# Kernel optimization log

Measured on AMD Instinct MI355X. Metric: run time of the kernel, lower is better.

Reference implementation:

```python
"""Hybrid bidirectional encoder trunk (DEPTH layers) applied to two request groups with shared weights.

Per layer:
  h = RMSNorm(x)
  one combined input projection h @ w_in -> [NA q,k,v | retention q,k,v,g | branch gate logits A,R]
  branch A: 2-D neighbourhood attention on the 64-wide token grid (8x16 clamped window, learned 2-D relative bias)
  branch R: bidirectional multi-scale retention (chunkwise recurrent, one scan per direction, per-head GroupNorm, swish gate)
  each branch projected to D_MODEL, merged by per-channel sigmoid gates from h, then one output projection; residual add
  h = RMSNorm(x); gated MLP with centred depthwise conv (width 3) between up-projection and activation; residual add
Final RMSNorm.

Inputs : x_prompt (BATCH, SEQ, D_MODEL), x_sample (DEC_BATCH, DEC_SEQ, D_MODEL), weights stacked over DEPTH.
Outputs: (y_prompt (BATCH, SEQ, D_MODEL), y_sample (DEC_BATCH, DEC_SEQ, D_MODEL)).
"""
import jax, jax.numpy as jnp
from jax import lax
import numpy as np

D_MODEL = 1024
BATCH = 16
SEQ = 4096
DEPTH = 4
DEC_BATCH = 1
DEC_SEQ = 16384

GRID_W = 64
NA_HEADS = 8
NA_HEAD_DIM = 64
NA_WIDTH = NA_HEADS * NA_HEAD_DIM
NA_WH = 8
NA_WW = 16
RET_HEADS = 4
RET_QK_DIM = 128
RET_V_DIM = 256
RET_QK_WIDTH = RET_HEADS * RET_QK_DIM
RET_V_WIDTH = RET_HEADS * RET_V_DIM
RET_CHUNK = 128
ROPE_BASE = 10000.0
D_FF = 2816
CONV_WIDTH = 3
EPS = 1e-6
SPLIT_SIZES = (NA_WIDTH, NA_WIDTH, NA_WIDTH,
               RET_QK_WIDTH, RET_QK_WIDTH, RET_V_WIDTH, RET_V_WIDTH,
               D_MODEL, D_MODEL)
D_IN = sum(SPLIT_SIZES)


def rms_norm(x, g):
    xf = x.astype(jnp.float32)
    y = xf * lax.rsqrt(jnp.mean(xf * xf, axis=-1, keepdims=True) + EPS)
    return (y * g.astype(jnp.float32)).astype(x.dtype)


def rope_tables(seq_len):
    inv_freq = ROPE_BASE ** (-jnp.arange(0, RET_QK_DIM, 2, dtype=jnp.float32) / RET_QK_DIM)
    ang = jnp.arange(seq_len, dtype=jnp.float32)[:, None] * inv_freq[None, :]
    return jnp.cos(ang)[:, None, :], jnp.sin(ang)[:, None, :]


def apply_rope(x, cos, sin):
    x1, x2 = jnp.split(x, 2, axis=-1)
    return jnp.concatenate([x1 * cos - x2 * sin, x1 * sin + x2 * cos], axis=-1)


def neighborhood_attention(q, k, v, rel_bias):
    """q,k,v: (B, S, H, dh); rel_bias: (H, 2*NA_WH-1, 2*NA_WW-1). Returns (B, S, H*dh)."""
    B, S, H, dh = q.shape
    rows = S // GRID_W
    wh = min(NA_WH, rows)
    scale = dh ** -0.5
    q = q.reshape(B, rows, GRID_W, H, dh)
    k = k.reshape(B, rows, GRID_W, H, dh)
    v = v.reshape(B, rows, GRID_W, H, dh)
    col = np.arange(GRID_W)
    col_start = np.clip(col - NA_WW // 2, 0, GRID_W - NA_WW)
    col_idx = col_start[:, None] + np.arange(NA_WW)[None, :]
    col_bias_idx = (col_idx - col[:, None]) + (NA_WW - 1)

    def one_row(r):
        rs = jnp.clip(r - wh // 2, 0, rows - wh)
        q_r = lax.dynamic_index_in_dim(q, r, axis=1, keepdims=False)
        k_band = lax.dynamic_slice_in_dim(k, rs, wh, axis=1)
        v_band = lax.dynamic_slice_in_dim(v, rs, wh, axis=1)
        k_win = k_band[:, :, col_idx]
        v_win = v_band[:, :, col_idx]
        s = jnp.einsum('bqhd,bwqchd->bhqwc', q_r, k_win).astype(jnp.float32) * scale
        row_bias_idx = (rs + jnp.arange(wh) - r) + (NA_WH - 1)
        bias = rel_bias[:, row_bias_idx[:, None, None], col_bias_idx[None, :, :]]
        s = s + jnp.transpose(bias, (0, 2, 1, 3)).astype(jnp.float32)[None]
        p = jax.nn.softmax(s.reshape(B, H, GRID_W, wh * NA_WW), axis=-1)
        p = p.reshape(B, H, GRID_W, wh, NA_WW).astype(v.dtype)
        return jnp.einsum('bhqwc,bwqchd->bqhd', p, v_win)

    out = lax.map(one_row, jnp.arange(rows))
    return jnp.transpose(out, (1, 0, 2, 3, 4)).reshape(B, S, H * dh)


def retention_scan(q, k, v, log_gamma, inclusive):
    """Chunkwise recurrent retention, one direction.
    q,k: (B,H,S,dk), v: (B,H,S,dv) float32; log_gamma: (H,). Returns (B,H,S,dv)."""
    B, H, S, dk = q.shape
    dv = v.shape[-1]
    C = RET_CHUNK
    N = S // C
    qc = jnp.transpose(q.reshape(B, H, N, C, dk), (2, 0, 1, 3, 4))
    kc = jnp.transpose(k.reshape(B, H, N, C, dk), (2, 0, 1, 3, 4))
    vc = jnp.transpose(v.reshape(B, H, N, C, dv), (2, 0, 1, 3, 4))
    idx = jnp.arange(C, dtype=jnp.float32)
    diff = idx[:, None] - idx[None, :]
    mask = diff >= 0 if inclusive else diff > 0
    lg = log_gamma[:, None, None]
    d_intra = jnp.where(mask[None], jnp.exp(jnp.maximum(diff, 0.0)[None] * lg), 0.0)
    q_decay = jnp.exp((idx + 1.0)[None, :] * log_gamma[:, None])[None, :, :, None]
    k_decay = jnp.exp((C - 1.0 - idx)[None, :] * log_gamma[:, None])[None, :, :, None]
    chunk_decay = jnp.exp(C * log_gamma)[None, :, None, None]

    def step(state, inp):
        q_i, k_i, v_i = inp
        intra = jnp.einsum('bhid,bhjd->bhij', q_i, k_i) * d_intra[None]
        o = jnp.einsum('bhij,bhjv->bhiv', intra, v_i) + \
            jnp.einsum('bhid,bhdv->bhiv', q_i * q_decay, state)
        state = state * chunk_decay + jnp.einsum('bhjd,bhjv->bhdv', k_i * k_decay, v_i)
        return state, o

    state0 = jnp.zeros((B, H, dk, dv), jnp.float32)
    _, o = lax.scan(step, state0, (qc, kc, vc))
    return jnp.transpose(o, (1, 2, 0, 3, 4)).reshape(B, H, S, dv)


def bidirectional_retention(q, k, v, lg_fwd, lg_bwd):
    """q,k: (B,S,H,dk), v: (B,S,H,dv) float32 -> (B,H,S,dv).
    Decay matrix: gamma_f^(n-m) for m<=n, gamma_b^(m-n) for m>n."""
    q = jnp.transpose(q, (0, 2, 1, 3))
    k = jnp.transpose(k, (0, 2, 1, 3))
    v = jnp.transpose(v, (0, 2, 1, 3))
    fwd = retention_scan(q, k, v, lg_fwd, True)
    bwd = retention_scan(q[:, :, ::-1], k[:, :, ::-1], v[:, :, ::-1], lg_bwd, False)[:, :, ::-1]
    return fwd + bwd


def head_group_norm(o, g):
    mu = jnp.mean(o, axis=-1, keepdims=True)
    var = jnp.mean(jnp.square(o - mu), axis=-1, keepdims=True)
    y = (o - mu) * lax.rsqrt(var + EPS)
    B, H, S, dv = o.shape
    y = jnp.transpose(y, (0, 2, 1, 3)).reshape(B, S, H * dv)
    return y * g.astype(jnp.float32)


def centred_depthwise_conv(u, w):
    up = jnp.pad(u, ((0, 0), (1, 1), (0, 0)))
    return up[:, :-2] * w[0] + up[:, 1:-1] * w[1] + up[:, 2:] * w[2]


def trunk(x, norm_mix_g, w_in, na_rel_bias, ret_decay_fwd, ret_decay_bwd, ret_norm_g,
          w_branch_attn, w_branch_ret, w_out, norm_ffn_g, w_up, ffn_conv_w, w_down, norm_final_g):
    B, S, _ = x.shape
    cos, sin = rope_tables(S)
    split_at = np.cumsum(SPLIT_SIZES)[:-1].tolist()
    for l in range(DEPTH):
        h = rms_norm(x, norm_mix_g[l])
        proj = h @ w_in[l]
        na_q, na_k, na_v, r_q, r_k, r_v, r_g, gate_a, gate_r = jnp.split(proj, split_at, axis=-1)
        a = neighborhood_attention(na_q.reshape(B, S, NA_HEADS, NA_HEAD_DIM),
                                   na_k.reshape(B, S, NA_HEADS, NA_HEAD_DIM),
                                   na_v.reshape(B, S, NA_HEADS, NA_HEAD_DIM),
                                   na_rel_bias[l])
        rq = apply_rope(r_q.astype(jnp.float32).reshape(B, S, RET_HEADS, RET_QK_DIM), cos, sin)
        rk = apply_rope(r_k.astype(jnp.float32).reshape(B, S, RET_HEADS, RET_QK_DIM), cos, sin) * (RET_QK_DIM ** -0.5)
        rv = r_v.astype(jnp.float32).reshape(B, S, RET_HEADS, RET_V_DIM)
        ro = bidirectional_retention(rq, rk, rv,
                                     jax.nn.log_sigmoid(ret_decay_fwd[l].astype(jnp.float32)),
                                     jax.nn.log_sigmoid(ret_decay_bwd[l].astype(jnp.float32)))
        ro = (jax.nn.silu(r_g.astype(jnp.float32)) * head_group_norm(ro, ret_norm_g[l])).astype(x.dtype)
        y_a = a @ w_branch_attn[l]
        y_r = ro @ w_branch_ret[l]
        mixed = jax.nn.sigmoid(gate_a) * y_a + jax.nn.sigmoid(gate_r) * y_r
        x = x + mixed @ w_out[l]
        h = rms_norm(x, norm_ffn_g[l])
        u = centred_depthwise_conv(h @ w_up[l], ffn_conv_w[l])
        gate, val = jnp.split(u, 2, axis=-1)
        x = x + (jax.nn.gelu(gate) * val) @ w_down[l]
    return rms_norm(x, norm_final_g)


def setup_inputs(seed: int = 0) -> dict:
    key = jax.random.key(seed)
    ks = jax.random.split(key, 16)
    f32 = jnp.float32

    def nrm(k, shape, scale):
        return jax.random.normal(k, shape, f32) * scale

    base_decay = jnp.log(2.0 ** (5.0 + jnp.arange(RET_HEADS, dtype=f32)) - 1.0)
    return {
        "x_prompt": nrm(ks[0], (BATCH, SEQ, D_MODEL), 1.0),
        "x_sample": nrm(ks[1], (DEC_BATCH, DEC_SEQ, D_MODEL), 1.0),
        "norm_mix_g": 1.0 + nrm(ks[2], (DEPTH, D_MODEL), 0.02),
        "w_in": nrm(ks[3], (DEPTH, D_MODEL, D_IN), D_MODEL ** -0.5),
        "na_rel_bias": nrm(ks[4], (DEPTH, NA_HEADS, 2 * NA_WH - 1, 2 * NA_WW - 1), 0.1),
        "ret_decay_fwd": base_decay[None, :] + nrm(ks[5], (DEPTH, RET_HEADS), 0.1),
        "ret_decay_bwd": base_decay[None, :] + nrm(ks[6], (DEPTH, RET_HEADS), 0.1),
        "ret_norm_g": 1.0 + nrm(ks[7], (DEPTH, RET_V_WIDTH), 0.02),
        "w_branch_attn": nrm(ks[8], (DEPTH, NA_WIDTH, D_MODEL), NA_WIDTH ** -0.5),
        "w_branch_ret": nrm(ks[9], (DEPTH, RET_V_WIDTH, D_MODEL), RET_V_WIDTH ** -0.5),
        "w_out": nrm(ks[10], (DEPTH, D_MODEL, D_MODEL), D_MODEL ** -0.5),
        "norm_ffn_g": 1.0 + nrm(ks[11], (DEPTH, D_MODEL), 0.02),
        "w_up": nrm(ks[12], (DEPTH, D_MODEL, 2 * D_FF), D_MODEL ** -0.5),
        "ffn_conv_w": nrm(ks[13], (DEPTH, CONV_WIDTH, 2 * D_FF), CONV_WIDTH ** -0.5),
        "w_down": nrm(ks[14], (DEPTH, D_FF, D_MODEL), D_FF ** -0.5),
        "norm_final_g": 1.0 + nrm(ks[15], (D_MODEL,), 0.02),
    }


def reference(x_prompt, x_sample, norm_mix_g, w_in, na_rel_bias, ret_decay_fwd, ret_decay_bwd,
              ret_norm_g, w_branch_attn, w_branch_ret, w_out, norm_ffn_g, w_up, ffn_conv_w,
              w_down, norm_final_g):
    y_prompt = trunk(x_prompt, norm_mix_g, w_in, na_rel_bias, ret_decay_fwd, ret_decay_bwd, ret_norm_g,
                     w_branch_attn, w_branch_ret, w_out, norm_ffn_g, w_up, ffn_conv_w, w_down, norm_final_g)
    y_sample = trunk(x_sample, norm_mix_g, w_in, na_rel_bias, ret_decay_fwd, ret_decay_bwd, ret_norm_g,
                     w_branch_attn, w_branch_ret, w_out, norm_ffn_g, w_up, ffn_conv_w, w_down, norm_final_g)
    return (y_prompt, y_sample)
```

## Files before the change

### kernel.hip

```cpp
#include <hip/hip_runtime.h>
#include <hip/hip_cooperative_groups.h>
#include <cstdio>
namespace cg = cooperative_groups;

#define LAS __attribute__((address_space(3)))
typedef unsigned short bf16_t;
typedef short bf16x8 __attribute__((ext_vector_type(8)));
typedef short bf16x4 __attribute__((ext_vector_type(4)));
typedef float f32x4 __attribute__((ext_vector_type(4)));
typedef float f32x16 __attribute__((ext_vector_type(16)));
typedef unsigned u32x4 __attribute__((ext_vector_type(4)));
typedef unsigned u32x2 __attribute__((ext_vector_type(2)));

constexpr int D = 1024, MG = 16384, NPROJ = 5120, NPT = 2048, DFF = 2816, DFF2 = 5632, DEPTH = 4, NGROUPS = 5, DIN = 6656;
constexpr float EPS = 1e-6f;
constexpr int NTHREADS = 512;
constexpr int LDS_RSTD_OFF = 131072 + 1024;
constexpr int LDS_BYTES = 131072 + 1024 + 8192;

constexpr size_t WS_CTL = 0;
constexpr size_t WS_LG2 = 32768;
constexpr size_t WS_ROWSS1 = 262144;
constexpr size_t WS_ROWSS2 = WS_ROWSS1 + (size_t)MG * 16 * 4;
constexpr size_t WS_COSN = WS_ROWSS2 + (size_t)MG * 16 * 4;
constexpr size_t TAB_BYTES = (size_t)16384 * 64 * 4;
constexpr size_t WS_SINN = WS_COSN + TAB_BYTES;
constexpr size_t WS_COST = WS_SINN + TAB_BYTES;
constexpr size_t WS_SINT = WS_COST + TAB_BYTES;
constexpr size_t WS_W = WS_SINT + TAB_BYTES;
constexpr size_t W_IN_OFF = 0;
constexpr size_t W_A_OFF = W_IN_OFF + (size_t)7168 * 1024 * 2;
constexpr size_t W_R_OFF = W_A_OFF + (size_t)1024 * 512 * 2;
constexpr size_t W_O_OFF = W_R_OFF + (size_t)1024 * 1024 * 2;
constexpr size_t W_UP_OFF = W_O_OFF + (size_t)1024 * 1024 * 2;
constexpr size_t W_D_OFF = W_UP_OFF + (size_t)5632 * 1024 * 2;
constexpr size_t W_LAYER = W_D_OFF + (size_t)1024 * 2816 * 2;
constexpr size_t WS_XB = WS_W + W_LAYER * DEPTH;
constexpr size_t WS_PROJ = WS_XB + (size_t)MG * D * 2;
constexpr size_t WS_PROJT = WS_PROJ + (size_t)MG * NPROJ * 2;
constexpr size_t WS_A = WS_PROJT + (size_t)NPT * MG * 2;
constexpr size_t WS_RO = WS_A + (size_t)MG * 512 * 2;
constexpr size_t WS_TMP = WS_RO + (size_t)MG * D * 2;
constexpr size_t WS_MIXED = WS_TMP + (size_t)MG * D * 2;
constexpr size_t WS_STLOC = WS_MIXED + (size_t)MG * D * 2;
constexpr size_t WS_ST = WS_STLOC + (size_t)128 * 4 * 2 * 32768 * 4;
constexpr size_t WS_END = WS_ST + (size_t)128 * 4 * 2 * 32768 * 2;
static_assert((size_t)MG * DFF2 * 2 <= (size_t)MG * NPROJ * 2 + (size_t)NPT * MG * 2, "u must fit over proj+projT");
static_assert((size_t)MG * DFF * 2 <= (size_t)128 * 4 * 2 * 32768 * 4, "act must fit over STloc");
static_assert(WS_END <= ((size_t)1 << 30), "workspace over 1 GiB");

struct Params {
    const float* x_prompt; const float* x_sample; const float* norm_mix_g; const float* w_in; const float* na_rel_bias;
    const float* dec_f; const float* dec_b; const float* ret_norm_g; const float* w_ba; const float* w_br; const float* w_out;
    const float* norm_ffn_g; const float* w_up; const float* conv_w; const float* w_down; const float* norm_final_g;
    float* out; unsigned char* ws;
};

typedef __bf16 bf16v2_t __attribute__((ext_vector_type(2)));
typedef float f32v2_t __attribute__((ext_vector_type(2)));
__device__ __forceinline__ unsigned cvt_pk_bf16(float lo, float hi) { const f32v2_t v = {lo, hi}; const bf16v2_t r = __builtin_convertvector(v, bf16v2_t); return __builtin_bit_cast(unsigned, r); }
__device__ __forceinline__ float bf_lo(unsigned w) { return __uint_as_float(w << 16); }
__device__ __forceinline__ float bf_hi(unsigned w) { return __uint_as_float(w & 0xffff0000u); }
__device__ __forceinline__ float bf2f(bf16_t b) { return __uint_as_float(((unsigned)b) << 16); }
__device__ __forceinline__ float sigmoidf_(float x) { return __builtin_amdgcn_rcpf(1.0f + __expf(-x)); }
__device__ __forceinline__ void unpack8(const u32x4 w, float* f) { f[0] = bf_lo(w.x); f[1] = bf_hi(w.x); f[2] = bf_lo(w.y); f[3] = bf_hi(w.y); f[4] = bf_lo(w.z); f[5] = bf_hi(w.z); f[6] = bf_lo(w.w); f[7] = bf_hi(w.w); }
__device__ __forceinline__ u32x4 pack8(const float* f) { u32x4 w; w.x = cvt_pk_bf16(f[0], f[1]); w.y = cvt_pk_bf16(f[2], f[3]); w.z = cvt_pk_bf16(f[4], f[5]); w.w = cvt_pk_bf16(f[6], f[7]); return w; }
__device__ __forceinline__ f32x16 mfma32(bf16x8 a, bf16x8 b, f32x16 c) { return __builtin_amdgcn_mfma_f32_32x32x16_bf16(a, b, c, 0, 0, 0); }
__device__ __forceinline__ int otid() { int t = threadIdx.x; asm volatile("" : "+v"(t)); return t; }
__device__ __forceinline__ int ogrid() { int g = gridDim.x; asm volatile("" : "+s"(g)); return g; }
__device__ __forceinline__ f32x16 zero16() { return (f32x16){0.f, 0.f, 0.f, 0.f, 0.f, 0.f, 0.f, 0.f, 0.f, 0.f, 0.f, 0.f, 0.f, 0.f, 0.f, 0.f}; }
__device__ __forceinline__ float sum16(const float* p) { const f32x4 a = *(const f32x4*)p, b = *(const f32x4*)(p + 4), c = *(const f32x4*)(p + 8), d = *(const f32x4*)(p + 12); const f32x4 t = (a + b) + (c + d); return (t[0] + t[1]) + (t[2] + t[3]); }
__device__ __forceinline__ float shx(float v, int m, int lane) { return __int_as_float(__builtin_amdgcn_ds_bpermute((lane ^ m) << 2, __float_as_int(v))); }
__device__ __forceinline__ float wave_sum(float v, int lane) { v += shx(v, 32, lane); v += shx(v, 16, lane); v += shx(v, 8, lane); v += shx(v, 4, lane); v += shx(v, 2, lane); v += shx(v, 1, lane); return v; }

namespace pg8 {
constexpr int BM = 256, BK = 64, HALF = 128, HTB = HALF * BK * 2, STAGE_BYTES = 8 * HTB, NXCD = 8, WGM = 8;
__host__ __device__ __forceinline__ int lds_byte(int r, int c) { const int st = (r >> 4) * 2 + (c >> 5), rr = r & 15, cc = c & 31, ob = rr * 64 + cc * 2; return st * 1024 + (ob ^ (((ob >> 9) & 1) << 5)); }
__host__ __device__ __forceinline__ void stage_rc(int b, int& R, int& C) { const int st = b / 1024, sb = b % 1024, swz = sb ^ (((sb >> 9) & 1) << 5); R = (st >> 1) * 16 + swz / 64; C = (st & 1) * 32 + (swz % 64) / 2; }
__host__ __device__ __forceinline__ int perm32(int rho) { const int n = rho >> 4, i = rho & 15; return 8 * (i >> 2) + 4 * n + (i & 3); }
struct Unit { int pm, pn, idx; };
struct Gemm { const bf16_t* A; const bf16_t* Bt; int M, N, K; };
struct StaticOrder {
    int nM, nN, nwg, G, c;
    __host__ __device__ void init(int M, int N, int G_, int c_) { nM = M / BM; nN = N / BM; nwg = nM * nN; G = G_; c = c_; }
    __host__ __device__ bool next(int i, Unit& u) const {
        const long L = (long)i * G + c; if (L >= nwg) return false;
        int wgid = (int)L; { const int q = nwg / NXCD, r = nwg % NXCD, xcd = wgid % NXCD, off = wgid / NXCD; wgid = (xcd < r ? xcd * (q + 1) : r * (q + 1) + (xcd - r) * q) + off; }
        const int nig = WGM * nN, gid = wgid / nig, fm = gid * WGM, gsz = (nM - fm) < WGM ? (nM - fm) : WGM;
        u.pm = fm + ((wgid % nig) % gsz); u.pn = (wgid % nig) / gsz; return true;
    }
    __device__ __forceinline__ void a_ready(const Unit&) const {}
    __device__ __forceinline__ void done(const Unit&) const {}
};

template <class Epi, class Sched>
__device__ __forceinline__ void gemm_phase(LAS unsigned char* lds, const Gemm g, const Sched& S, const Epi& E) {
    const int tid = otid(), wid = __builtin_amdgcn_readfirstlane(tid >> 6), lane = tid & 63, wr = wid >> 2, wc = wid & 3, fr = lane & 15, fq = lane >> 4;
    const int K = g.K, nt = K / BK;
    unsigned voffA[2], voffB[2];
#pragma unroll
    for (int i = 0; i < 2; ++i) { int R, C; stage_rc(tid * 16 + i * 8192, R, C); const int Rb = Epi::PERM ? ((R & ~31) + perm32(R & 31)) : R;
        voffA[i] = (unsigned)(R * K + C) * 2u; voffB[i] = (unsigned)(Rb * K + C) * 2u; }
    const size_t kstep = (size_t)(BK * 2);
    const size_t hstep = (size_t)HALF * K * 2;
    const size_t tstep = 2 * hstep;
    const unsigned ldsw = (unsigned)wid * 1024u;
    const int aoff = lds_byte(wr * 64 + fr, fq * 8), boff = lds_byte(wc * 32 + fr, fq * 8);
#define PG8_SA(b, h) (((b) * 2 + (h)) * HTB)
#define PG8_SB(b, h) ((4 + (b) * 2 + (h)) * HTB)
#define PG8_STAGE(bufoff, gbase, voff) do { _Pragma("unroll") for (int _i = 0; _i < 2; ++_i) \
        __builtin_amdgcn_global_load_lds((const unsigned*)((const char*)(gbase) + (voff)[_i]), (LAS unsigned*)(lds + (bufoff) + ldsw + _i * 8192), 16, 0, 0); } while (0)
#define PG8_LDA(dst, b, h) do { _Pragma("unroll") for (int m = 0; m < 4; ++m) _Pragma("unroll") for (int k = 0; k < 2; ++k) dst[m][k] = *(const LAS bf16x8*)(lds + PG8_SA(b, h) + aoff + m * 2048 + k * 1024); } while (0)
#define PG8_LDB(dst, b, h) do { _Pragma("unroll") for (int n = 0; n < 2; ++n) _Pragma("unroll") for (int k = 0; k < 2; ++k) dst[n][k] = *(const LAS bf16x8*)(lds + PG8_SB(b, h) + boff + n * 2048 + k * 1024); } while (0)
#define PG8_MMA(ai, bj, At, Bt) do { __builtin_amdgcn_s_setprio(1); _Pragma("unroll") for (int m = 0; m < 4; ++m) _Pragma("unroll") for (int n = 0; n < 2; ++n) _Pragma("unroll") for (int k = 0; k < 2; ++k) \
        acc[ai][bj][m][n] = __builtin_amdgcn_mfma_f32_16x16x32_bf16(Bt[n][k], At[m][k], acc[ai][bj][m][n], 0, 0, 0); __builtin_amdgcn_s_setprio(0); } while (0)
#define PG8_WAIT_V(n) asm volatile("s_waitcnt vmcnt(" #n ")" ::: "memory")
#define PG8_WAIT_L(n) asm volatile("s_waitcnt lgkmcnt(" #n ")" ::: "memory")
#define PG8_BAR __builtin_amdgcn_s_barrier()
#define PG8_SCHED __builtin_amdgcn_sched_barrier(0)
    Unit cur, nxt; int ui = 0;
    if (!S.next(0, cur)) return;
    cur.idx = 0;
    f32x4 acc[2][2][4][2];
#pragma unroll
    for (int a = 0; a < 2; ++a)
#pragma unroll
        for (int b = 0; b < 2; ++b)
#pragma unroll
            for (int m = 0; m < 4; ++m)
#pragma unroll
                for (int n = 0; n < 2; ++n) acc[a][b][m][n] = (f32x4){0.f, 0.f, 0.f, 0.f};
    bf16x8 At[4][2], B0[2][2], B1[2][2];
    const char* cA = (const char*)g.A + (size_t)cur.pm * tstep; const char* cB = (const char*)g.Bt + (size_t)cur.pn * tstep;
    S.a_ready(cur);
    PG8_STAGE(PG8_SB(0, 0), cB, voffB); PG8_STAGE(PG8_SA(0, 0), cA, voffA); PG8_STAGE(PG8_SB(0, 1), cB + hstep, voffB); PG8_STAGE(PG8_SA(0, 1), cA + hstep, voffA);
    if (wr == 1) PG8_BAR;
    PG8_WAIT_V(4); PG8_BAR;
    PG8_STAGE(PG8_SB(1, 0), cB + kstep, voffB); PG8_STAGE(PG8_SA(1, 0), cA + kstep, voffA); PG8_STAGE(PG8_SB(1, 1), cB + hstep + kstep, voffB);
    PG8_WAIT_V(6); PG8_BAR;
    for (;;) {
        const bool has_next = S.next(ui + 1, nxt); nxt.idx = ui + 1;
        const char* nA = has_next ? (const char*)g.A + (size_t)nxt.pm * tstep : cA; const char* nB = has_next ? (const char*)g.Bt + (size_t)nxt.pn * tstep : cB;
        for (int t = 0; t < nt; t += 2) {
            const bool last = (t == nt - 2);
            const char* a1 = cA + (size_t)(t + 1) * kstep;
            const char* a2 = last ? nA : cA + (size_t)(t + 2) * kstep; const char* b2 = last ? nB : cB + (size_t)(t + 2) * kstep;
            const char* a3 = a2 + kstep; const char* b3 = b2 + kstep;
            if (last && has_next) S.a_ready(nxt);
            if constexpr (Epi::MID > 0) { if (t == Epi::MID) E.mid(acc, cur, wr, wc, fr, fq); }
            PG8_LDB(B0, 0, 0); PG8_SCHED; PG8_LDA(At, 0, 0); PG8_STAGE(PG8_SA(1, 1), a1 + hstep, voffA);
            PG8_WAIT_L(8); PG8_BAR; PG8_WAIT_L(0); PG8_MMA(0, 0, At, B0); PG8_BAR; PG8_SCHED;
            PG8_LDB(B1, 0, 1); PG8_STAGE(PG8_SB(0, 0), b2, voffB);
            PG8_BAR; PG8_WAIT_L(0); PG8_MMA(0, 1, At, B1); PG8_BAR;
            PG8_LDA(At, 0, 1); PG8_STAGE(PG8_SA(0, 0), a2, voffA);
            PG8_BAR; PG8_WAIT_L(0); PG8_MMA(1, 0, At, B0); PG8_BAR; PG8_SCHED;
            PG8_STAGE(PG8_SB(0, 1), b2 + hstep, voffB);
            PG8_WAIT_V(6); PG8_BAR; PG8_MMA(1, 1, At, B1); PG8_BAR;
            PG8_LDB(B0, 1, 0); PG8_SCHED; PG8_LDA(At, 1, 0); PG8_STAGE(PG8_SA(0, 1), a2 + hstep, voffA);
            PG8_WAIT_L(8); PG8_BAR; PG8_WAIT_L(0); PG8_MMA(0, 0, At, B0); PG8_BAR; PG8_SCHED;
            PG8_LDB(B1, 1, 1); PG8_STAGE(PG8_SB(1, 0), b3, voffB);
            PG8_BAR; PG8_WAIT_L(0); PG8_MMA(0, 1, At, B1); PG8_BAR;
            PG8_LDA(At, 1, 1); PG8_STAGE(PG8_SA(1, 0), a3, voffA);
            PG8_BAR; PG8_WAIT_L(0); PG8_MMA(1, 0, At, B0); PG8_BAR; PG8_SCHED;
            PG8_STAGE(PG8_SB(1, 1), b3 + hstep, voffB);
            PG8_WAIT_V(6); PG8_BAR; PG8_MMA(1, 1, At, B1); PG8_BAR;
// ... 41 lines not shown
                    *(u32x4*)(rowp + bj * HALF) = w; } }
    }
};
struct EpiColScale {
    static constexpr bool PERM = true; static constexpr int MID = 0;
    bf16_t* O; int ldc; const LAS float* rl;
    __device__ __forceinline__ void operator()(const f32x4 (&acc)[2][2][4][2], const Unit& u, int wr, int wc, int fr, int fq) const {
        const int row0 = u.pm * BM + wr * 64 + fr, col0 = u.pn * BM + wc * 32 + 8 * fq;
        f32x4 sc[2][2];
#pragma unroll
        for (int bj = 0; bj < 2; ++bj)
#pragma unroll
            for (int n = 0; n < 2; ++n) sc[bj][n] = *(const LAS f32x4*)(rl + u.idx * 256 + wc * 32 + 8 * fq + bj * HALF + 4 * n);
#pragma unroll
        for (int ai = 0; ai < 2; ++ai)
#pragma unroll
            for (int m = 0; m < 4; ++m) { const int row = row0 + ai * HALF + m * 16; bf16_t* rowp = O + (size_t)row * ldc + col0;
#pragma unroll
                for (int bj = 0; bj < 2; ++bj) { const f32x4 v0 = acc[ai][bj][m][0] * sc[bj][0], v1 = acc[ai][bj][m][1] * sc[bj][1];
                    u32x4 w; w.x = cvt_pk_bf16(v0[0], v0[1]); w.y = cvt_pk_bf16(v0[2], v0[3]); w.z = cvt_pk_bf16(v1[0], v1[1]); w.w = cvt_pk_bf16(v1[2], v1[3]);
                    *(u32x4*)(rowp + bj * HALF) = w; } }
    }
};
struct EpiGate {
    static constexpr bool PERM = true; static constexpr int MID = 0;
    const bf16_t* gate; const bf16_t* addsrc; bf16_t* O;
    __device__ __forceinline__ void operator()(const f32x4 (&acc)[2][2][4][2], const Unit& u, int wr, int wc, int fr, int fq) const {
        const int row0 = u.pm * BM + wr * 64 + fr, col0 = u.pn * BM + wc * 32 + 8 * fq;
#pragma unroll
        for (int ai = 0; ai < 2; ++ai)
#pragma unroll
            for (int m = 0; m < 4; ++m) { const int row = row0 + ai * HALF + m * 16;
#pragma unroll
                for (int bj = 0; bj < 2; ++bj) { const int col = col0 + bj * HALF;
                    float gf[8], r[8]; unpack8(*(const u32x4*)(gate + (size_t)row * NPROJ + col), gf);
                    const f32x4 v0 = acc[ai][bj][m][0], v1 = acc[ai][bj][m][1];
#pragma unroll
                    for (int j = 0; j < 4; ++j) { r[j] = v0[j] * sigmoidf_(gf[j]); r[4 + j] = v1[j] * sigmoidf_(gf[4 + j]); }
                    if (addsrc) { float af[8]; unpack8(*(const u32x4*)(addsrc + (size_t)row * D + col), af);
#pragma unroll
                        for (int j = 0; j < 8; ++j) r[j] += af[j]; }
                    *(u32x4*)(O + (size_t)row * D + col) = pack8(r); } }
    }
};
struct EpiMerge {
    static constexpr bool PERM = true; static constexpr int MID = 8;
// ... 33 lines not shown
    __device__ __forceinline__ void operator()(const f32x4 (&acc)[2][2][4][2], const Unit& u, int wr, int wc, int fr, int fq) const {
        const int row0 = u.pm * BM + wr * 64 + fr, col0 = u.pn * BM + wc * 32 + 8 * fq;
#pragma unroll
        for (int ai = 0; ai < 2; ++ai)
#pragma unroll
            for (int m = 0; m < 4; ++m) { const int row = row0 + ai * HALF + m * 16; float ss = 0.f;
#pragma unroll
                for (int bj = 0; bj < 2; ++bj) { const size_t off = (size_t)row * D + col0 + bj * HALF;
                    float b[8], r[8]; unpack8(*(const u32x4*)(xb + off), b);
                    const f32x4 v0 = acc[ai][bj][m][0], v1 = acc[ai][bj][m][1];
#pragma unroll
                    for (int j = 0; j < 4; ++j) { b[j] += v0[j]; b[4 + j] += v1[j]; }
                    const u32x4 w = pack8(b);
                    *(u32x4*)(xb + off) = w;
                    unpack8(w, r);
#pragma unroll
                    for (int j = 0; j < 8; ++j) ss += r[j] * r[j]; }
                { const int ln = fr + 16 * fq; ss += shx(ss, 16, ln); ss += shx(ss, 32, ln); }
                if (fq == 0) rowss[(size_t)row * 16 + u.pn * 4 + wc] = ss; }
    }
};
}

template <class Sched> __device__ __forceinline__ void fill_rstd(LAS float* rl, const float* rowss, const Sched& S, bool by_col) {
    const int tid = otid();
    for (int e = tid; e < 8 * 256; e += NTHREADS) { pg8::Unit u; const int i = e >> 8;
        if (S.next(i, u)) { const int r = (by_col ? u.pn : u.pm) * 256 + (e & 255); rl[e] = rsqrtf(sum16(rowss + (size_t)r * 16) * (1.0f / 1024.0f) + EPS); } }
    __syncthreads();
}

__device__ __forceinline__ int win_srccol(int nd) {
    if (nd < 1024) return nd;
    if (nd < 1536) return 1536 + (nd - 1024);
    if (nd < 2048) return 2048 + (nd - 1536);
    if (nd < 3072) return 3584 + (nd - 2048);
    if (nd < 4096) return 4608 + (nd - 3072);
    if (nd < 5120) return 5632 + (nd - 4096);
    nd -= 5120;
    if (nd < 512) return 1024 + nd;
    if (nd < 1024) return 2048 + (nd - 512);
    return 2560 + (nd - 1024);
}
__device__ __forceinline__ void conv_tile(const float* __restrict__ src, int ld_src, int k0, int nsrc0, bf16_t* dst, int ldd, int ndst0, const float* gsc, LAS float* tile, int kdst0 = 0) {
    const int t = otid();
#pragma unroll
    for (int i = 0; i < 2; ++i) { const int r = (t >> 4) + 32 * i, c = (t & 15) * 4;
        const float4 v = *(const float4*)(src + (size_t)(k0 + r) * ld_src + nsrc0 + c);
        const float s = gsc ? gsc[k0 + r] : 1.0f;
        tile[r * 65 + c] = v.x * s; tile[r * 65 + c + 1] = v.y * s; tile[r * 65 + c + 2] = v.z * s; tile[r * 65 + c + 3] = v.w * s; }
    __syncthreads();
// ... 38 lines not shown
    for (int row = blockIdx.x * 8 + (tid >> 6); row < MG; row += nw) {
        const float4* p = (const float4*)(xin + (size_t)row * D); float ss = 0.f;
#pragma unroll
        for (int i = 0; i < 4; ++i) { const float4 v = p[lane + 64 * i];
            u32x2 w; w.x = cvt_pk_bf16(v.x, v.y); w.y = cvt_pk_bf16(v.z, v.w); *(u32x2*)(xb + (size_t)row * D + (lane + 64 * i) * 4) = w;
            const float a0 = bf_lo(w.x), a1 = bf_hi(w.x), a2 = bf_lo(w.y), a3 = bf_hi(w.y); ss += a0 * a0 + a1 * a1 + a2 * a2 + a3 * a3; }
        ss = wave_sum(ss, lane);
        if (lane < 16) rowss1[(size_t)row * 16 + lane] = lane == 0 ? ss : 0.f;
    }
}
__device__ __forceinline__ void phase_final(const bf16_t* __restrict__ xb, float* xo, const float* rowss1, const float* __restrict__ gfin) {
    const int tid = otid(), lane = tid & 63, nw = ogrid() * 8;
    for (int row = blockIdx.x * 8 + (tid >> 6); row < MG; row += nw) {
        const float rs = rsqrtf(sum16(rowss1 + (size_t)row * 16) * (1.0f / 1024.0f) + EPS);
#pragma unroll
        for (int i = 0; i < 2; ++i) { const int c8 = (lane + 64 * i) * 8; float x[8]; unpack8(*(const u32x4*)(xb + (size_t)row * D + c8), x);
            const f32x4 g0 = *(const f32x4*)(gfin + c8), g1 = *(const f32x4*)(gfin + c8 + 4);
            *(f32x4*)(xo + (size_t)row * D + c8) = (f32x4){x[0] * rs * g0[0], x[1] * rs * g0[1], x[2] * rs * g0[2], x[3] * rs * g0[3]};
            *(f32x4*)(xo + (size_t)row * D + c8 + 4) = (f32x4){x[4] * rs * g1[0], x[5] * rs * g1[1], x[6] * rs * g1[2], x[7] * rs * g1[3]}; }
    }
}
__device__ __forceinline__ float gelu_tanh(float x) { const float t = fmaf(x * x, -0.10294324f, -2.30220819f);
    return x * __builtin_amdgcn_rcpf(1.0f + __builtin_amdgcn_exp2f(x * t)); }
__device__ __forceinline__ void phase_convact(const bf16_t* __restrict__ u, bf16_t* act, const float* __restrict__ cw  , int seqlen, float* rowss2) {
    const int gt = blockIdx.x * NTHREADS + otid(), nth = ogrid() * NTHREADS;
    for (int id = gt; id < 2048 * 352; id += nth) {
        const int tb = id / 352, c = (id % 352) * 8, t0 = tb * 8;
        const u32x4 z = (u32x4){0u, 0u, 0u, 0u};
        u32x4 g[10], v[10];
        const bool has_prev = (t0 & (seqlen - 1)) != 0, has_next = ((t0 + 8) & (seqlen - 1)) != 0;
#pragma unroll
        for (int r = 0; r < 10; ++r) { const bool ok = (r == 0) ? has_prev : ((r == 9) ? has_next : true);
            g[r] = z; v[r] = z;
            if (ok) { g[r] = *(const u32x4*)(u + (size_t)(t0 - 1 + r) * DFF2 + c); v[r] = *(const u32x4*)(u + (size_t)(t0 - 1 + r) * DFF2 + DFF + c); } }
        float wg[3][8], wv[3][8];
#pragma unroll
        for (int k = 0; k < 3; ++k) {
            const f32x4 a0 = *(const f32x4*)(cw + k * DFF2 + c), a1 = *(const f32x4*)(cw + k * DFF2 + c + 4);
            const f32x4 b0 = *(const f32x4*)(cw + k * DFF2 + DFF + c), b1 = *(const f32x4*)(cw + k * DFF2 + DFF + c + 4);
#pragma unroll
            for (int j = 0; j < 4; ++j) { wg[k][j] = a0[j]; wg[k][4 + j] = a1[j]; wv[k][j] = b0[j]; wv[k][4 + j] = b1[j]; } }
#pragma unroll
        for (int i = 0; i < 8; ++i) {
            float a[8], b[8], cc[8], r[8], gg[8], vv[8];
            unpack8(g[i], a); unpack8(g[i + 1], b); unpack8(g[i + 2], cc);
#pragma unroll
            for (int j = 0; j < 8; ++j) gg[j] = a[j] * wg[0][j] + b[j] * wg[1][j] + cc[j] * wg[2][j];
            unpack8(v[i], a); unpack8(v[i + 1], b); unpack8(v[i + 2], cc);
#pragma unroll
// ... 330 lines not shown
            asm volatile("s_waitcnt vmcnt(0)" ::: "memory");
        }
    }
    __syncthreads();
}

__device__ __forceinline__ unsigned char* opq(unsigned char* p) { asm volatile("" : "+s"(p)); return p; }
#define WSP(T, off) ((T*)(opq(P.ws) + (off)))
#define XBAR() do { XcdBarrier _b; _b.bar = (unsigned*)(opq(P.ws) + WS_CTL); _b.x = (unsigned)__builtin_amdgcn_readfirstlane((int)xb_xcc_id()); _b.st = (volatile LAS unsigned*)(lds + 131072); xcd_barrier(_b); } while (0)
__global__ void __launch_bounds__(NTHREADS, 2) fwd_megakernel(Params P) {
    extern __shared__ __attribute__((aligned(16))) unsigned char lds_raw[];
    LAS unsigned char* lds = (LAS unsigned char*)lds_raw;
    cg::grid_group grid = cg::this_grid();
    const int G = ogrid(), bid = blockIdx.x;
    volatile LAS unsigned* xst = (volatile LAS unsigned*)(lds + 131072);
    if (threadIdx.x < 4) xst[threadIdx.x] = 0u;
    __syncthreads();
    (void)xcd_barrier_post((unsigned*)(P.ws + WS_CTL), xst);

    phase_prologue(P, lds);
    grid.sync();
    XBAR();

    for (int grp = 0; grp < NGROUPS; ++grp) {
        const float* xin = grp < 4 ? P.x_prompt + (size_t)grp * MG * D : P.x_sample;
        float* xo = P.out + (size_t)grp * MG * D;
        const int seqlen = grp < 4 ? 4096 : 16384;
        phase_init(xin, WSP(bf16_t, WS_XB), WSP(float, WS_ROWSS1), WSP(float, WS_ROWSS2));
        XBAR();
        for (int l = 0; l < DEPTH; ++l) {
            const size_t wl = WS_W + (size_t)l * W_LAYER;
            { pg8::Gemm g{WSP(bf16_t, WS_XB), WSP(const bf16_t, wl + W_IN_OFF), MG, NPROJ, D}; pg8::StaticOrder S; S.init(MG, NPROJ, G, bid);
              LAS float* rl = (LAS float*)(lds + LDS_RSTD_OFF); fill_rstd(rl, WSP(float, WS_ROWSS1), S, false);
              pg8::EpiRowScale E{WSP(bf16_t, WS_PROJ), NPROJ, rl}; pg8::gemm_phase(lds, g, S, E); }
            { pg8::Gemm g{WSP(const bf16_t, wl + W_IN_OFF + (size_t)NPROJ * D * 2), WSP(bf16_t, WS_XB), NPT, MG, D}; pg8::StaticOrder S; S.init(NPT, MG, G, bid);
              LAS float* rl = (LAS float*)(lds + LDS_RSTD_OFF); fill_rstd(rl, WSP(float, WS_ROWSS1), S, true);
              pg8::EpiColScale E{WSP(bf16_t, WS_PROJT), MG, rl}; pg8::gemm_phase(lds, g, S, E); }
            XBAR();
            { { const int tid = otid(), wv = __builtin_amdgcn_readfirstlane(tid >> 6), ln = tid & 63;
                for (int it = bid * 8 + wv; it < 2048; it += G * 8) na_item(WSP(bf16_t, WS_PROJ), WSP(bf16_t, WS_PROJT), WSP(bf16_t, WS_A), P.na_rel_bias + (size_t)l * 8 * 465, it, seqlen, lds, wv, ln);
                __syncthreads(); }
              for (int it = bid; it < 512; it += G) { const int h = it & 3;
                  const float* tab = WSP(const float, WS_LG2) + (l * 4 + h) * 2; const float lgf2 = tab[0], lgb2 = tab[1];
                  r1_item(WSP(bf16_t, WS_PROJT), WSP(bf16_t, WS_STLOC), WSP(float, WS_COST), WSP(float, WS_SINT), lgf2, lgb2, it, seqlen, lds); } }
            XBAR();
            phase_scan(WSP(bf16_t, WS_STLOC), WSP(bf16_t, WS_ST), P.dec_f + l * 4, P.dec_b + l * 4, seqlen);
            XBAR();
            for (int it = bid; it < 512; it += G) { const int h = it & 3;
                const float* tab = WSP(const float, WS_LG2) + (l * 4 + h) * 2; const float lgf2 = tab[0], lgb2 = tab[1];
                r3_item(WSP(bf16_t, WS_PROJ), WSP(bf16_t, WS_PROJT), WSP(bf16_t, WS_ST), WSP(bf16_t, WS_A), WSP(float, WS_COSN), WSP(float, WS_SINN), P.ret_norm_g + (size_t)l * 1024, lgf2, lgb2, it, seqlen, lds); }
            XBAR();
            { pg8::Gemm g{WSP(bf16_t, WS_A), WSP(const bf16_t, wl + W_A_OFF), MG, D, 1536}; pg8::StaticOrder S; S.init(MG, D, G, bid);
              pg8::EpiMerge E{WSP(bf16_t, WS_PROJ) + 3072, WSP(bf16_t, WS_PROJ) + 4096, WSP(bf16_t, WS_MIXED)}; pg8::gemm_phase(lds, g, S, E); }
            XBAR();
            { pg8::Gemm g{WSP(bf16_t, WS_MIXED), WSP(const bf16_t, wl + W_O_OFF), MG, D, D}; pg8::StaticOrder S; S.init(MG, D, G, bid);
              pg8::EpiResid E{WSP(bf16_t, WS_XB), WSP(float, WS_ROWSS2)}; pg8::gemm_phase(lds, g, S, E); }
            XBAR();
            { pg8::Gemm g{WSP(bf16_t, WS_XB), WSP(const bf16_t, wl + W_UP_OFF), MG, DFF2, D}; pg8::StaticOrder S; S.init(MG, DFF2, G, bid);
              LAS float* rl = (LAS float*)(lds + LDS_RSTD_OFF); fill_rstd(rl, WSP(float, WS_ROWSS2), S, false);
              pg8::EpiRowScale E{WSP(bf16_t, WS_PROJ), DFF2, rl}; pg8::gemm_phase(lds, g, S, E); }
            XBAR();
            phase_convact(WSP(bf16_t, WS_PROJ), WSP(bf16_t, WS_STLOC), P.conv_w + (size_t)l * 3 * DFF2, seqlen, WSP(float, WS_ROWSS2));
            XBAR();
            { pg8::Gemm g{WSP(bf16_t, WS_STLOC), WSP(const bf16_t, wl + W_D_OFF), MG, D, DFF}; pg8::StaticOrder S; S.init(MG, D, G, bid);
              pg8::EpiResid E{WSP(bf16_t, WS_XB), WSP(float, WS_ROWSS1)}; pg8::gemm_phase(lds, g, S, E); }
            XBAR();
        }
        phase_final(WSP(bf16_t, WS_XB), xo, WSP(float, WS_ROWSS1), P.norm_final_g);
        XBAR();
    }
}

extern "C" void kernel_launch(void* const* d_in, const int* in_sizes, int n_in, void* d_out, int out_size, void* d_ws, size_t ws_size, hipStream_t stream) {
    static int grid_blocks = 0;
    if (grid_blocks == 0) {
        if (n_in != 16 || ws_size < WS_END) { fprintf(stderr, "kernel_launch: unexpected n_in %d or ws_size %zu (< %zu)\n", n_in, ws_size, (size_t)WS_END); grid_blocks = -1; return; }
        int dev = 0, cus = 0, per_cu = 0;
        hipGetDevice(&dev);
        hipDeviceGetAttribute(&cus, hipDeviceAttributeMultiprocessorCount, dev);
        if (hipFuncSetAttribute((const void*)fwd_megakernel, hipFuncAttributeMaxDynamicSharedMemorySize, LDS_BYTES) != hipSuccess) { fprintf(stderr, "kernel_launch: hipFuncSetAttribute failed\n"); grid_blocks = -1; return; }
        hipOccupancyMaxActiveBlocksPerMultiprocessor(&per_cu, (const void*)fwd_megakernel, NTHREADS, LDS_BYTES);
        if (per_cu < 1) { fprintf(stderr, "kernel_launch: occupancy query says %d blocks per CU\n", per_cu); per_cu = 1; }
        (void)hipGetLastError();
        grid_blocks = cus;
    }
    if (grid_blocks < 0) return;
    if (hipMemsetAsync((char*)d_ws + WS_CTL, 0, 16384, stream) != hipSuccess) { fprintf(stderr, "kernel_launch: memset of barrier words failed\n"); return; }
    Params p{};
    p.x_prompt = (const float*)d_in[0]; p.x_sample = (const float*)d_in[1]; p.norm_mix_g = (const float*)d_in[2]; p.w_in = (const float*)d_in[3]; p.na_rel_bias = (const float*)d_in[4];
    p.dec_f = (const float*)d_in[5]; p.dec_b = (const float*)d_in[6]; p.ret_norm_g = (const float*)d_in[7]; p.w_ba = (const float*)d_in[8]; p.w_br = (const float*)d_in[9]; p.w_out = (const float*)d_in[10];
    p.norm_ffn_g = (const float*)d_in[11]; p.w_up = (const float*)d_in[12]; p.conv_w = (const float*)d_in[13]; p.w_down = (const float*)d_in[14]; p.norm_final_g = (const float*)d_in[15];
// ... 6 lines not shown
```

Before: 18.63 ms.

## Pair request groups for FFN GEMMs and merge both input-projection GEMMs into one phase

Groups are processed two at a time, with M=32768 rows, in the FFN up-GEMM, conv/activation and down-GEMM phases. The mixing branch still runs per group. The normal and transposed input projections now share one scheduled GEMM phase through a combined order and epilogue, which removes one grid barrier and the tail idle time between them. The larger FFN phases aim to fill the CUs better and cut the number of grid barriers. The cost is a larger workspace and LDS footprint, plus more complex scheduling state.

Result: no change. 18.31 ms (-1.7%).

```diff
diff --git a/kernel.hip b/kernel.hip
--- a/kernel.hip
+++ b/kernel.hip
@@ -16,13 +16,13 @@
 constexpr float EPS = 1e-6f;
 constexpr int NTHREADS = 512;
 constexpr int LDS_RSTD_OFF = 131072 + 1024;
-constexpr int LDS_BYTES = 131072 + 1024 + 8192;
+constexpr int LDS_BYTES = 131072 + 1024 + 12288;
 
 constexpr size_t WS_CTL = 0;
 constexpr size_t WS_LG2 = 32768;
 constexpr size_t WS_ROWSS1 = 262144;
-constexpr size_t WS_ROWSS2 = WS_ROWSS1 + (size_t)MG * 16 * 4;
-constexpr size_t WS_COSN = WS_ROWSS2 + (size_t)MG * 16 * 4;
+constexpr size_t WS_ROWSS2 = WS_ROWSS1 + (size_t)2 * MG * 16 * 4;
+constexpr size_t WS_COSN = WS_ROWSS2 + (size_t)2 * MG * 16 * 4;
 constexpr size_t TAB_BYTES = (size_t)16384 * 64 * 4;
 constexpr size_t WS_SINN = WS_COSN + TAB_BYTES;
 constexpr size_t WS_COST = WS_SINN + TAB_BYTES;
@@ -36,17 +36,18 @@
 constexpr size_t W_D_OFF = W_UP_OFF + (size_t)5632 * 1024 * 2;
 constexpr size_t W_LAYER = W_D_OFF + (size_t)1024 * 2816 * 2;
 constexpr size_t WS_XB = WS_W + W_LAYER * DEPTH;
-constexpr size_t WS_PROJ = WS_XB + (size_t)MG * D * 2;
+constexpr size_t WS_S = WS_XB + (size_t)2 * MG * D * 2;
+constexpr size_t WS_PROJ = WS_S;
 constexpr size_t WS_PROJT = WS_PROJ + (size_t)MG * NPROJ * 2;
 constexpr size_t WS_A = WS_PROJT + (size_t)NPT * MG * 2;
-constexpr size_t WS_RO = WS_A + (size_t)MG * 512 * 2;
-constexpr size_t WS_TMP = WS_RO + (size_t)MG * D * 2;
-constexpr size_t WS_MIXED = WS_TMP + (size_t)MG * D * 2;
+constexpr size_t WS_MIXED = WS_A + (size_t)MG * 1536 * 2;
 constexpr size_t WS_STLOC = WS_MIXED + (size_t)MG * D * 2;
-constexpr size_t WS_ST = WS_STLOC + (size_t)128 * 4 * 2 * 32768 * 4;
-constexpr size_t WS_END = WS_ST + (size_t)128 * 4 * 2 * 32768 * 2;
-static_assert((size_t)MG * DFF2 * 2 <= (size_t)MG * NPROJ * 2 + (size_t)NPT * MG * 2, "u must fit over proj+projT");
-static_assert((size_t)MG * DFF * 2 <= (size_t)128 * 4 * 2 * 32768 * 4, "act must fit over STloc");
+constexpr size_t WS_ST = WS_STLOC + (size_t)128 * 4 * 2 * 32768 * 2;
+constexpr size_t WS_MIX_END = WS_ST + (size_t)128 * 4 * 2 * 32768 * 2;
+constexpr size_t WS_U = WS_S;
+constexpr size_t WS_ACT = WS_U + (size_t)2 * MG * DFF2 * 2;
+constexpr size_t WS_FFN_END = WS_ACT + (size_t)2 * MG * DFF * 2;
+constexpr size_t WS_END = WS_MIX_END > WS_FFN_END ? WS_MIX_END : WS_FFN_END;
 static_assert(WS_END <= ((size_t)1 << 30), "workspace over 1 GiB");
 
 struct Params {
@@ -78,19 +79,32 @@
 __host__ __device__ __forceinline__ int lds_byte(int r, int c) { const int st = (r >> 4) * 2 + (c >> 5), rr = r & 15, cc = c & 31, ob = rr * 64 + cc * 2; return st * 1024 + (ob ^ (((ob >> 9) & 1) << 5)); }
 __host__ __device__ __forceinline__ void stage_rc(int b, int& R, int& C) { const int st = b / 1024, sb = b % 1024, swz = sb ^ (((sb >> 9) & 1) << 5); R = (st >> 1) * 16 + swz / 64; C = (st & 1) * 32 + (swz % 64) / 2; }
 __host__ __device__ __forceinline__ int perm32(int rho) { const int n = rho >> 4, i = rho & 15; return 8 * (i >> 2) + 4 * n + (i & 3); }
-struct Unit { int pm, pn, idx; };
+struct Unit { int pm, pn, idx, kind; };
 struct Gemm { const bf16_t* A; const bf16_t* Bt; int M, N, K; };
 struct StaticOrder {
     int nM, nN, nwg, G, c;
     __host__ __device__ void init(int M, int N, int G_, int c_) { nM = M / BM; nN = N / BM; nwg = nM * nN; G = G_; c = c_; }
-    __host__ __device__ bool next(int i, Unit& u) const {
-        const long L = (long)i * G + c; if (L >= nwg) return false;
+    __host__ __device__ bool next(int i, Unit& u) const { return at((long)i * G + c, u); }
+    __host__ __device__ bool at(long L, Unit& u) const {
+        if (L >= nwg) return false;
+        u.kind = 0;
         int wgid = (int)L; { const int q = nwg / NXCD, r = nwg % NXCD, xcd = wgid % NXCD, off = wgid / NXCD; wgid = (xcd < r ? xcd * (q + 1) : r * (q + 1) + (xcd - r) * q) + off; }
         const int nig = WGM * nN, gid = wgid / nig, fm = gid * WGM, gsz = (nM - fm) < WGM ? (nM - fm) : WGM;
         u.pm = fm + ((wgid % nig) % gsz); u.pn = (wgid % nig) / gsz; return true;
     }
     __device__ __forceinline__ void a_ready(const Unit&) const {}
     __device__ __forceinline__ void done(const Unit&) const {}
+    __device__ __forceinline__ const char* abase(const Gemm& g, const Unit& u, size_t tstep) const { return (const char*)g.A + (size_t)u.pm * tstep; }
+    __device__ __forceinline__ const char* bbase(const Gemm& g, const Unit& u, size_t tstep) const { return (const char*)g.Bt + (size_t)u.pn * tstep; }
+};
+struct P1Order {
+    StaticOrder s0, s1; int G, c; const bf16_t* wt2;
+    __device__ void init(int G_, int c_, const bf16_t* wt2_) { s0.init(MG, NPROJ, G_, c_); s1.init(NPT, MG, G_, c_); G = G_; c = c_; wt2 = wt2_; }
+    __device__ bool next(int i, Unit& u) const { const long L = (long)i * G + c; if (L < 1280) return s0.at(L, u); if (!s1.at(L - 1280, u)) return false; u.kind = 1; return true; }
+    __device__ __forceinline__ void a_ready(const Unit&) const {}
+    __device__ __forceinline__ void done(const Unit&) const {}
+    __device__ __forceinline__ const char* abase(const Gemm& g, const Unit& u, size_t tstep) const { return (u.kind ? (const char*)wt2 : (const char*)g.A) + (size_t)u.pm * tstep; }
+    __device__ __forceinline__ const char* bbase(const Gemm& g, const Unit& u, size_t tstep) const { return (u.kind ? (const char*)g.A : (const char*)g.Bt) + (size_t)u.pn * tstep; }
 };
 
 template <class Epi, class Sched>
@@ -131,7 +145,7 @@
 #pragma unroll
                 for (int n = 0; n < 2; ++n) acc[a][b][m][n] = (f32x4){0.f, 0.f, 0.f, 0.f};
     bf16x8 At[4][2], B0[2][2], B1[2][2];
-    const char* cA = (const char*)g.A + (size_t)cur.pm * tstep; const char* cB = (const char*)g.Bt + (size_t)cur.pn * tstep;
+    const char* cA = S.abase(g, cur, tstep); const char* cB = S.bbase(g, cur, tstep);
     S.a_ready(cur);
     PG8_STAGE(PG8_SB(0, 0), cB, voffB); PG8_STAGE(PG8_SA(0, 0), cA, voffA); PG8_STAGE(PG8_SB(0, 1), cB + hstep, voffB); PG8_STAGE(PG8_SA(0, 1), cA + hstep, voffA);
     if (wr == 1) PG8_BAR;
@@ -140,7 +154,7 @@
     PG8_WAIT_V(6); PG8_BAR;
     for (;;) {
         const bool has_next = S.next(ui + 1, nxt); nxt.idx = ui + 1;
-        const char* nA = has_next ? (const char*)g.A + (size_t)nxt.pm * tstep : cA; const char* nB = has_next ? (const char*)g.Bt + (size_t)nxt.pn * tstep : cB;
+        const char* nA = has_next ? S.abase(g, nxt, tstep) : cA; const char* nB = has_next ? S.bbase(g, nxt, tstep) : cB;
         for (int t = 0; t < nt; t += 2) {
             const bool last = (t == nt - 2);
             const char* a1 = cA + (size_t)(t + 1) * kstep;
@@ -228,6 +242,11 @@
                     *(u32x4*)(rowp + bj * HALF) = w; } }
     }
 };
+struct EpiP1 {
+    static constexpr bool PERM = true; static constexpr int MID = 0;
+    EpiRowScale e0; EpiColScale e1;
+    __device__ __forceinline__ void operator()(const f32x4 (&acc)[2][2][4][2], const Unit& u, int wr, int wc, int fr, int fq) const { if (u.kind == 0) e0(acc, u, wr, wc, fr, fq); else e1(acc, u, wr, wc, fr, fq); }
+};
 struct EpiGate {
     static constexpr bool PERM = true; static constexpr int MID = 0;
     const bf16_t* gate; const bf16_t* addsrc; bf16_t* O;
@@ -307,10 +326,10 @@
 };
 }
 
-template <class Sched> __device__ __forceinline__ void fill_rstd(LAS float* rl, const float* rowss, const Sched& S, bool by_col) {
+template <class Sched> __device__ __forceinline__ void fill_rstd(LAS float* rl, const float* rowss, const Sched& S, int by_col  ) {
     const int tid = otid();
-    for (int e = tid; e < 8 * 256; e += NTHREADS) { pg8::Unit u; const int i = e >> 8;
-        if (S.next(i, u)) { const int r = (by_col ? u.pn : u.pm) * 256 + (e & 255); rl[e] = rsqrtf(sum16(rowss + (size_t)r * 16) * (1.0f / 1024.0f) + EPS); } }
+    for (int e = tid; e < 12 * 256; e += NTHREADS) { pg8::Unit u; const int i = e >> 8;
+        if (S.next(i, u)) { const bool bc = by_col < 0 ? (u.kind != 0) : (by_col != 0); const int r = (bc ? u.pn : u.pm) * 256 + (e & 255); rl[e] = rsqrtf(sum16(rowss + (size_t)r * 16) * (1.0f / 1024.0f) + EPS); } }
     __syncthreads();
 }
 
@@ -395,9 +414,11 @@
 }
 __device__ __forceinline__ float gelu_tanh(float x) { const float t = fmaf(x * x, -0.10294324f, -2.30220819f);
     return x * __builtin_amdgcn_rcpf(1.0f + __builtin_amdgcn_exp2f(x * t)); }
-__device__ __forceinline__ void phase_convact(const bf16_t* __restrict__ u, bf16_t* act, const float* __restrict__ cw  , int seqlen, float* rowss2) {
+__device__ __forceinline__ void phase_convact(const bf16_t* __restrict__ u, bf16_t* act, const float* __restrict__ cw  , int seqlen, int nrows) {
     const int gt = blockIdx.x * NTHREADS + otid(), nth = ogrid() * NTHREADS;
-    for (int id = gt; id < 2048 * 352; id += nth) {
+    int nr = nrows; asm volatile("" : "+s"(nr));
+    const int ntask = (nr >> 3) * 352;
+    for (int id = gt; id < ntask; id += nth) {
         const int tb = id / 352, c = (id % 352) * 8, t0 = tb * 8;
         const u32x4 z = (u32x4){0u, 0u, 0u, 0u};
         u32x4 g[10], v[10];
@@ -774,51 +795,53 @@
     grid.sync();
     XBAR();
 
-    for (int grp = 0; grp < NGROUPS; ++grp) {
-        const float* xin = grp < 4 ? P.x_prompt + (size_t)grp * MG * D : P.x_sample;
-        float* xo = P.out + (size_t)grp * MG * D;
-        const int seqlen = grp < 4 ? 4096 : 16384;
-        phase_init(xin, WSP(bf16_t, WS_XB), WSP(float, WS_ROWSS1), WSP(float, WS_ROWSS2));
+    for (int pr = 0; pr < 3; ++pr) {
+        const int ngr = pr < 2 ? 2 : 1, g0 = 2 * pr, seqlen = pr < 2 ? 4096 : 16384, MM = ngr * MG;
+        for (int gi = 0; gi < ngr; ++gi) { const int grp = g0 + gi;
+            const float* xin = grp < 4 ? P.x_prompt + (size_t)grp * MG * D : P.x_sample;
+            phase_init(xin, WSP(bf16_t, WS_XB) + (size_t)gi * MG * D, WSP(float, WS_ROWSS1) + (size_t)gi * MG * 16, WSP(float, WS_ROWSS2)); }
         XBAR();
         for (int l = 0; l < DEPTH; ++l) {
             const size_t wl = WS_W + (size_t)l * W_LAYER;
-            { pg8::Gemm g{WSP(bf16_t, WS_XB), WSP(const bf16_t, wl + W_IN_OFF), MG, NPROJ, D}; pg8::StaticOrder S; S.init(MG, NPROJ, G, bid);
-              LAS float* rl = (LAS float*)(lds + LDS_RSTD_OFF); fill_rstd(rl, WSP(float, WS_ROWSS1), S, false);
-              pg8::EpiRowScale E{WSP(bf16_t, WS_PROJ), NPROJ, rl}; pg8::gemm_phase(lds, g, S, E); }
-            { pg8::Gemm g{WSP(const bf16_t, wl + W_IN_OFF + (size_t)NPROJ * D * 2), WSP(bf16_t, WS_XB), NPT, MG, D}; pg8::StaticOrder S; S.init(NPT, MG, G, bid);
-              LAS float* rl = (LAS float*)(lds + LDS_RSTD_OFF); fill_rstd(rl, WSP(float, WS_ROWSS1), S, true);
-              pg8::EpiColScale E{WSP(bf16_t, WS_PROJT), MG, rl}; pg8::gemm_phase(lds, g, S, E); }
+            for (int gi = 0; gi < ngr; ++gi) {
+                const size_t xoff = (size_t)gi * MG * D, roff = (size_t)gi * MG * 16;
+                { pg8::Gemm g{WSP(bf16_t, WS_XB) + xoff, WSP(const bf16_t, wl + W_IN_OFF), MG, NPROJ, D};
+                  pg8::P1Order S; S.init(G, bid, WSP(const bf16_t, wl + W_IN_OFF + (size_t)NPROJ * D * 2));
+                  LAS float* rl = (LAS float*)(lds + LDS_RSTD_OFF); fill_rstd(rl, WSP(float, WS_ROWSS1) + roff, S, -1);
+                  pg8::EpiP1 E{pg8::EpiRowScale{WSP(bf16_t, WS_PROJ), NPROJ, rl}, pg8::EpiColScale{WSP(bf16_t, WS_PROJT), MG, rl}}; pg8::gemm_phase(lds, g, S, E); }
+                XBAR();
+                { { const int tid = otid(), wv = __builtin_amdgcn_readfirstlane(tid >> 6), ln = tid & 63;
+                    for (int it = bid * 8 + wv; it < 2048; it += G * 8) na_item(WSP(bf16_t, WS_PROJ), WSP(bf16_t, WS_PROJT), WSP(bf16_t, WS_A), P.na_rel_bias + (size_t)l * 8 * 465, it, seqlen, lds, wv, ln);
+                    __syncthreads(); }
+                  for (int it = bid; it < 512; it += G) { const int h = it & 3;
+                      const float* tab = WSP(const float, WS_LG2) + (l * 4 + h) * 2; const float lgf2 = tab[0], lgb2 = tab[1];
+                      r1_item(WSP(bf16_t, WS_PROJT), WSP(bf16_t, WS_STLOC), WSP(float, WS_COST), WSP(float, WS_SINT), lgf2, lgb2, it, seqlen, lds); } }
+                XBAR();
+                phase_scan(WSP(bf16_t, WS_STLOC), WSP(bf16_t, WS_ST), P.dec_f + l * 4, P.dec_b + l * 4, seqlen);
+                XBAR();
+                for (int it = bid; it < 512; it += G) { const int h = it & 3;
+                    const float* tab = WSP(const float, WS_LG2) + (l * 4 + h) * 2; const float lgf2 = tab[0], lgb2 = tab[1];
+                    r3_item(WSP(bf16_t, WS_PROJ), WSP(bf16_t, WS_PROJT), WSP(bf16_t, WS_ST), WSP(bf16_t, WS_A), WSP(float, WS_COSN), WSP(float, WS_SINN), P.ret_norm_g + (size_t)l * 1024, lgf2, lgb2, it, seqlen, lds); }
+                XBAR();
+                { pg8::Gemm g{WSP(bf16_t, WS_A), WSP(const bf16_t, wl + W_A_OFF), MG, D, 1536}; pg8::StaticOrder S; S.init(MG, D, G, bid);
+                  pg8::EpiMerge E{WSP(bf16_t, WS_PROJ) + 3072, WSP(bf16_t, WS_PROJ) + 4096, WSP(bf16_t, WS_MIXED)}; pg8::gemm_phase(lds, g, S, E); }
+                XBAR();
+                { pg8::Gemm g{WSP(bf16_t, WS_MIXED), WSP(const bf16_t, wl + W_O_OFF), MG, D, D}; pg8::StaticOrder S; S.init(MG, D, G, bid);
+                  pg8::EpiResid E{WSP(bf16_t, WS_XB) + xoff, WSP(float, WS_ROWSS2) + roff}; pg8::gemm_phase(lds, g, S, E); }
+                XBAR();
+            }
+            { pg8::Gemm g{WSP(bf16_t, WS_XB), WSP(const bf16_t, wl + W_UP_OFF), MM, DFF2, D}; pg8::StaticOrder S; S.init(MM, DFF2, G, bid);
+              LAS float* rl = (LAS float*)(lds + LDS_RSTD_OFF); fill_rstd(rl, WSP(float, WS_ROWSS2), S, 0);
+              pg8::EpiRowScale E{WSP(bf16_t, WS_U), DFF2, rl}; pg8::gemm_phase(lds, g, S, E); }
             XBAR();
-            { { const int tid = otid(), wv = __builtin_amdgcn_readfirstlane(tid >> 6), ln = tid & 63;
-                for (int it = bid * 8 + wv; it < 2048; it += G * 8) na_item(WSP(bf16_t, WS_PROJ), WSP(bf16_t, WS_PROJT), WSP(bf16_t, WS_A), P.na_rel_bias + (size_t)l * 8 * 465, it, seqlen, lds, wv, ln);
-                __syncthreads(); }
-              for (int it = bid; it < 512; it += G) { const int h = it & 3;
-                  const float* tab = WSP(const float, WS_LG2) + (l * 4 + h) * 2; const float lgf2 = tab[0], lgb2 = tab[1];
-                  r1_item(WSP(bf16_t, WS_PROJT), WSP(bf16_t, WS_STLOC), WSP(float, WS_COST), WSP(float, WS_SINT), lgf2, lgb2, it, seqlen, lds); } }
+            phase_convact(WSP(bf16_t, WS_U), WSP(bf16_t, WS_ACT), P.conv_w + (size_t)l * 3 * DFF2, seqlen, MM);
             XBAR();
-            phase_scan(WSP(bf16_t, WS_STLOC), WSP(bf16_t, WS_ST), P.dec_f + l * 4, P.dec_b + l * 4, seqlen);
-            XBAR();
-            for (int it = bid; it < 512; it += G) { const int h = it & 3;
-                const float* tab = WSP(const float, WS_LG2) + (l * 4 + h) * 2; const float lgf2 = tab[0], lgb2 = tab[1];
-                r3_item(WSP(bf16_t, WS_PROJ), WSP(bf16_t, WS_PROJT), WSP(bf16_t, WS_ST), WSP(bf16_t, WS_A), WSP(float, WS_COSN), WSP(float, WS_SINN), P.ret_norm_g + (size_t)l * 1024, lgf2, lgb2, it, seqlen, lds); }
-            XBAR();
-            { pg8::Gemm g{WSP(bf16_t, WS_A), WSP(const bf16_t, wl + W_A_OFF), MG, D, 1536}; pg8::StaticOrder S; S.init(MG, D, G, bid);
-              pg8::EpiMerge E{WSP(bf16_t, WS_PROJ) + 3072, WSP(bf16_t, WS_PROJ) + 4096, WSP(bf16_t, WS_MIXED)}; pg8::gemm_phase(lds, g, S, E); }
-            XBAR();
-            { pg8::Gemm g{WSP(bf16_t, WS_MIXED), WSP(const bf16_t, wl + W_O_OFF), MG, D, D}; pg8::StaticOrder S; S.init(MG, D, G, bid);
-              pg8::EpiResid E{WSP(bf16_t, WS_XB), WSP(float, WS_ROWSS2)}; pg8::gemm_phase(lds, g, S, E); }
-            XBAR();
-            { pg8::Gemm g{WSP(bf16_t, WS_XB), WSP(const bf16_t, wl + W_UP_OFF), MG, DFF2, D}; pg8::StaticOrder S; S.init(MG, DFF2, G, bid);
-              LAS float* rl = (LAS float*)(lds + LDS_RSTD_OFF); fill_rstd(rl, WSP(float, WS_ROWSS2), S, false);
-              pg8::EpiRowScale E{WSP(bf16_t, WS_PROJ), DFF2, rl}; pg8::gemm_phase(lds, g, S, E); }
-            XBAR();
-            phase_convact(WSP(bf16_t, WS_PROJ), WSP(bf16_t, WS_STLOC), P.conv_w + (size_t)l * 3 * DFF2, seqlen, WSP(float, WS_ROWSS2));
-            XBAR();
-            { pg8::Gemm g{WSP(bf16_t, WS_STLOC), WSP(const bf16_t, wl + W_D_OFF), MG, D, DFF}; pg8::StaticOrder S; S.init(MG, D, G, bid);
+            { pg8::Gemm g{WSP(bf16_t, WS_ACT), WSP(const bf16_t, wl + W_D_OFF), MM, D, DFF}; pg8::StaticOrder S; S.init(MM, D, G, bid);
               pg8::EpiResid E{WSP(bf16_t, WS_XB), WSP(float, WS_ROWSS1)}; pg8::gemm_phase(lds, g, S, E); }
             XBAR();
         }
-        phase_final(WSP(bf16_t, WS_XB), xo, WSP(float, WS_ROWSS1), P.norm_final_g);
+        for (int gi = 0; gi < ngr; ++gi) { const int grp = g0 + gi;
+            phase_final(WSP(bf16_t, WS_XB) + (size_t)gi * MG * D, P.out + (size_t)grp * MG * D, WSP(float, WS_ROWSS1) + (size_t)gi * MG * 16, P.norm_final_g); }
         XBAR();
     }
 }
```
